# Performance work log

Measured on AMD Instinct MI355X. Metric: run time of the kernel, lower is better.

The kernel has to match this reference:

```python
import math
import jax, jax.numpy as jnp
from jax import lax

D_MODEL = 1024
BATCH = 8
SEQ = 2048
DEPTH = 4
DEC_BATCH = 128
DEC_SEQ = 4
PAST_LEN = 8192

W_A = D_MODEL // 2
POOL_WINDOWS = (2, 4, 8, 16)
POOL_GROUP = W_A // len(POOL_WINDOWS)
POOL_BUF = max(POOL_WINDOWS) - 1
HEAD_DIM = 64
N_HEADS = (D_MODEL // 2) // HEAD_DIM
KV_HEADS = 2
Q_PER_KV = N_HEADS // KV_HEADS
W_B = N_HEADS * HEAD_DIM
KV_W = KV_HEADS * HEAD_DIM
WINDOW = 128
BLOCK = WINDOW
ROT_DIM = HEAD_DIM // 4
ROPE_THETA = 500000.0
W_C = D_MODEL // 2
SSM_CH = 16
SSM_GROUPS = W_C // SSM_CH
SSM_STATE = 64
N_BRANCH = 3
D_FF = -(-(8 * D_MODEL // 3) // 256) * 256
EPS = 1e-6
IN_SPLITS = (W_A, W_A + W_B, W_A + W_B + KV_W, W_A + W_B + 2 * KV_W, W_A + W_B + 2 * KV_W + W_C)
IN_COLS = W_A + W_B + 2 * KV_W + W_C + N_BRANCH * D_MODEL


def _rmsnorm(x, g):
    xf = x.astype(jnp.float32)
    r = lax.rsqrt(jnp.mean(xf * xf, axis=-1, keepdims=True) + EPS)
    return (xf * r).astype(x.dtype) * g


def _rope(x, pos):
    f32 = jnp.float32
    inv = ROPE_THETA ** (-jnp.arange(0, ROT_DIM, 2, dtype=f32) / ROT_DIM)
    ang = pos.astype(f32)[:, None] * inv[None, :]
    cos = jnp.cos(ang)[None, :, None, :]
    sin = jnp.sin(ang)[None, :, None, :]
    xr = x[..., :ROT_DIM].astype(f32)
    x1, x2 = xr[..., : ROT_DIM // 2], xr[..., ROT_DIM // 2:]
    rot = jnp.concatenate([x1 * cos - x2 * sin, x2 * cos + x1 * sin], axis=-1).astype(x.dtype)
    return jnp.concatenate([rot, x[..., ROT_DIM:]], axis=-1)


def _sink_attend(s, mask, sinks, v, eq_pv):
    s = jnp.where(mask, s, -jnp.inf)
    sk = sinks.astype(jnp.float32).reshape(KV_HEADS, Q_PER_KV, 1, 1)
    m = jnp.maximum(jnp.max(s, axis=-1, keepdims=True), sk)
    p = jnp.exp(s - m)
    den = jnp.sum(p, axis=-1, keepdims=True) + jnp.exp(sk - m)
    return jnp.einsum(eq_pv, (p / den).astype(v.dtype), v)


def _swa_prompt(q, k, v, sinks):
    bsz, seq = q.shape[:2]
    nb = seq // BLOCK
    qb = q.reshape(bsz, nb, BLOCK, KV_HEADS, Q_PER_KV, HEAD_DIM)

    def band(t):
        tb = t.reshape(bsz, nb, BLOCK, KV_HEADS, HEAD_DIM)
        prev = jnp.concatenate([jnp.zeros_like(tb[:, :1]), tb[:, :-1]], axis=1)
        return jnp.concatenate([prev, tb], axis=2)

    kb, vb = band(k), band(v)
    s = jnp.einsum("bnqgrd,bnkgd->bngrqk", qb, kb, preferred_element_type=jnp.float32) * (HEAD_DIM ** -0.5)
    qi = jnp.arange(BLOCK)[:, None]
    kj = jnp.arange(2 * BLOCK)[None, :]
    diff = BLOCK + qi - kj
    in_band = (diff >= 0) & (diff < WINDOW)
    blk = jnp.arange(nb)[:, None, None]
    mask = in_band[None] & ((blk > 0) | (kj >= BLOCK)[None])
    mask = mask[None, :, None, None]
    o = _sink_attend(s, mask, sinks, vb, "bngrqk,bnkgd->bnqgrd")
    return o.reshape(bsz, seq, W_B), k[:, -WINDOW:], v[:, -WINDOW:]


def _swa_sample(q, k, v, ck, cv, pos, sinks):
    bsz, t = q.shape[:2]
    wb = ck.shape[1]
    ke = jnp.concatenate([ck, k], axis=1)
    ve = jnp.concatenate([cv, v], axis=1)
    kpos = PAST_LEN - wb + jnp.arange(wb + t, dtype=jnp.int32)
    diff = pos[:, None] - kpos[None, :]
    mask = (diff >= 0) & (diff < WINDOW)
    qg = q.reshape(bsz, t, KV_HEADS, Q_PER_KV, HEAD_DIM)
    s = jnp.einsum("bqgrd,bkgd->bgrqk", qg, ke, preferred_element_type=jnp.float32) * (HEAD_DIM ** -0.5)
    o = _sink_attend(s, mask, sinks, ve, "bgrqk,bkgd->bqgrd")
    return o.reshape(bsz, t, W_B), ke[:, -wb:], ve[:, -wb:]


def _pool_mix(xa, prev, pos, pool_w, pool_scale):
    t = xa.shape[1]
    xe = jnp.concatenate([prev, xa], axis=1)
    cs = jnp.cumsum(xe.astype(jnp.float32), axis=1)
    cs = jnp.concatenate([jnp.zeros_like(cs[:, :1]), cs], axis=1)
    end = cs[:, POOL_BUF + 1:]
    outs = []
    for g, w in enumerate(POOL_WINDOWS):
        lo, hi = g * POOL_GROUP, (g + 1) * POOL_GROUP
        start = cs[:, POOL_BUF + 1 - w: POOL_BUF + 1 - w + t, lo:hi]
        cnt = jnp.minimum(pos + 1, w).astype(jnp.float32)[None, :, None]
        d = ((end[..., lo:hi] - start) / cnt - xa[..., lo:hi].astype(jnp.float32)).astype(xa.dtype)
        outs.append(d @ pool_w[g])
    y = jnp.concatenate(outs, axis=-1) * pool_scale
    return y, xe[:, -POOL_BUF:]


def _lin_combine(left, right):
    return (left[0] * right[0], right[0] * left[1] + right[1])


def _s5(u, h0_re, h0_im, a_re, a_im, log_dt, b_re, b_im, c_re, c_im, d, w_glu):
    f32 = jnp.float32
    bsz, t = u.shape[:2]
    uf = u.astype(f32).reshape(bsz, t, SSM_GROUPS, SSM_CH)
    a = lax.complex(a_re.astype(f32), a_im.astype(f32))
    dt = jnp.exp(log_dt.astype(f32))[:, None]
    a_bar = jnp.exp(a * dt)
    b = lax.complex(b_re.astype(f32), b_im.astype(f32))
    b_bar = ((a_bar - 1.0) / a)[..., None] * b
    drive = jnp.einsum("gpc,btgc->btgp", b_bar, uf.astype(jnp.complex64))
    h0 = lax.complex(h0_re.astype(f32), h0_im.astype(f32))
    drive = drive.at[:, 0].add(a_bar[None] * h0)
    decay = jnp.broadcast_to(a_bar, drive.shape)
    _, h = lax.associative_scan(_lin_combine, (decay, drive), axis=1)
    cm = lax.complex(c_re.astype(f32), c_im.astype(f32))
    y = jnp.einsum("gcp,btgp->btgc", cm, h).real + d.astype(f32).reshape(SSM_GROUPS, SSM_CH) * uf
    y = jax.nn.gelu(y.reshape(bsz, t, W_C)).astype(u.dtype)
    y = y * jax.nn.sigmoid(y @ w_glu)
    h_last = h[:, -1]
    return y, h_last.real.astype(h0_re.dtype), h_last.imag.astype(h0_re.dtype)


def _layer(x, c, pos, win_k, win_v, pool_prev, h0_re, h0_im, lp):
    bsz, t, _ = x.shape
    if pool_prev is None:
        pool_prev = jnp.zeros((bsz, POOL_BUF, W_A), x.dtype)
        h0_re = jnp.zeros((bsz, SSM_GROUPS, SSM_STATE), x.dtype)
        h0_im = jnp.zeros((bsz, SSM_GROUPS, SSM_STATE), x.dtype)
    mod = jax.nn.silu(c) @ lp["w_ada"] + lp["b_ada"]
    sh1, sc1, g1, sh2, sc2, g2 = [m[:, None, :] for m in jnp.split(mod, 6, axis=-1)]
    h = _rmsnorm(x, lp["norm1_g"]) * (1.0 + sc1) + sh1
    z = h @ lp["w_in"]
    xa, q, k, v, u, gates = jnp.split(z, list(IN_SPLITS), axis=-1)
    q = _rope(q.reshape(bsz, t, N_HEADS, HEAD_DIM), pos)
    k = _rope(k.reshape(bsz, t, KV_HEADS, HEAD_DIM), pos)
    v = v.reshape(bsz, t, KV_HEADS, HEAD_DIM)
    ya, pool_new = _pool_mix(xa, pool_prev, pos, lp["pool_w"], lp["pool_scale"])
    if win_k is None:
        yb, k_new, v_new = _swa_prompt(q, k, v, lp["attn_sinks"])
    else:
        yb, k_new, v_new = _swa_sample(q, k, v, win_k, win_v, pos, lp["attn_sinks"])
    yc, hre, him = _s5(u, h0_re, h0_im, lp["ssm_a_re"], lp["ssm_a_im"], lp["ssm_log_dt"], lp["ssm_b_re"],
                       lp["ssm_b_im"], lp["ssm_c_re"], lp["ssm_c_im"], lp["ssm_d"], lp["w_glu"])
    ga, gb, gc = jnp.split(jax.nn.sigmoid(gates), N_BRANCH, axis=-1)
    merged = ga * (ya @ lp["w_branch_a"]) + gb * (yb @ lp["w_branch_b"]) + gc * (yc @ lp["w_branch_c"])
    x = x + g1 * (merged @ lp["w_out"])
    h2 = _rmsnorm(x, lp["norm2_g"]) * (1.0 + sc2) + sh2
    a_up, b_up = jnp.split(h2 @ lp["w_ffn_in"], 2, axis=-1)
    x = x + g2 * ((jax.nn.silu(a_up) * b_up) @ lp["w_ffn_out"])
    return x, k_new, v_new, pool_new, hre, him


def setup_inputs(seed: int = 0) -> dict:
    key = jax.random.key(seed)
    ks = iter(jax.random.split(key, 48))
    f32 = jnp.float32

    def nrm(shape, s=1.0):
        return s * jax.random.normal(next(ks), shape, f32)

    L, D = DEPTH, D_MODEL
    win = min(WINDOW, PAST_LEN)
    n_idx = jnp.arange(SSM_STATE, dtype=f32)
    return {
        "x_prompt": nrm((BATCH, SEQ, D)),
        "x_sample": nrm((DEC_BATCH, DEC_SEQ, D)),
        "cache_win_k": nrm((L, DEC_BATCH, win, KV_HEADS, HEAD_DIM)),
        "cache_win_v": nrm((L, DEC_BATCH, win, KV_HEADS, HEAD_DIM)),
        "state_pool": nrm((L, DEC_BATCH, POOL_BUF, W_A)),
        "state_ssm_re": nrm((L, DEC_BATCH, SSM_GROUPS, SSM_STATE), 0.5),
        "state_ssm_im": nrm((L, DEC_BATCH, SSM_GROUPS, SSM_STATE), 0.5),
        "c_prompt": nrm((BATCH, D)),
        "c_sample": nrm((DEC_BATCH, D)),
        "norm1_g": 1.0 + nrm((L, D), 0.05),
        "norm2_g": 1.0 + nrm((L, D), 0.05),
        "w_ada": nrm((L, D, 6 * D), 0.5 * D ** -0.5),
        "b_ada": nrm((L, 6 * D), 0.02),
        "w_in": nrm((L, D, IN_COLS), D ** -0.5),
        "pool_w": nrm((L, len(POOL_WINDOWS), POOL_GROUP, POOL_GROUP), POOL_GROUP ** -0.5),
        "pool_scale": 1.0 + nrm((L, W_A), 0.1),
        "attn_sinks": nrm((L, N_HEADS), 0.5),
        "ssm_a_re": -0.5 * jnp.exp(nrm((L, SSM_GROUPS, SSM_STATE), 0.05)),
        "ssm_a_im": math.pi * n_idx + nrm((L, SSM_GROUPS, SSM_STATE), 0.05),
        "ssm_log_dt": jax.random.uniform(next(ks), (L, SSM_GROUPS), f32, math.log(1e-3), math.log(1e-1)),
        "ssm_b_re": nrm((L, SSM_GROUPS, SSM_STATE, SSM_CH), (2 * SSM_CH) ** -0.5),
        "ssm_b_im": nrm((L, SSM_GROUPS, SSM_STATE, SSM_CH), (2 * SSM_CH) ** -0.5),
        "ssm_c_re": nrm((L, SSM_GROUPS, SSM_CH, SSM_STATE), SSM_STATE ** -0.5),
        "ssm_c_im": nrm((L, SSM_GROUPS, SSM_CH, SSM_STATE), SSM_STATE ** -0.5),
        "ssm_d": nrm((L, W_C)),
        "w_glu": nrm((L, W_C, W_C), W_C ** -0.5),
        "w_branch_a": nrm((L, W_A, D), W_A ** -0.5),
        "w_branch_b": nrm((L, W_B, D), W_B ** -0.5),
        "w_branch_c": nrm((L, W_C, D), W_C ** -0.5),
        "w_out": nrm((L, D, D), D ** -0.5),
        "w_ffn_in": nrm((L, D, 2 * D_FF), D ** -0.5),
        "w_ffn_out": nrm((L, D_FF, D), D_FF ** -0.5),
        "final_norm_g": 1.0 + nrm((D,), 0.05),
    }


def reference(x_prompt, x_sample, cache_win_k, cache_win_v, state_pool, state_ssm_re, state_ssm_im,
              c_prompt, c_sample, norm1_g, norm2_g, w_ada, b_ada, w_in, pool_w, pool_scale, attn_sinks,
              ssm_a_re, ssm_a_im, ssm_log_dt, ssm_b_re, ssm_b_im, ssm_c_re, ssm_c_im, ssm_d, w_glu,
              w_branch_a, w_branch_b, w_branch_c, w_out, w_ffn_in, w_ffn_out, final_norm_g):
    pos_p = jnp.arange(x_prompt.shape[1], dtype=jnp.int32)
    pos_s = PAST_LEN + jnp.arange(x_sample.shape[1], dtype=jnp.int32)
    hp, hs = x_prompt, x_sample
    pk, pv, ppool, pre, pim = [], [], [], [], []
# ... rest of the reference not shown
```

## Files before the change

### kernel.hip

```cpp
#include <hip/hip_runtime.h>
#include <hip/hip_cooperative_groups.h>
#include <cstdio>
#include <cstdint>
#include <cmath>
namespace cg = cooperative_groups;

#ifndef MK_MULTI
#define MK_MULTI 0
#endif

__device__ __forceinline__ int lane_id_v() { int l; asm volatile("v_mbcnt_lo_u32_b32 %0, -1, 0\n\tv_mbcnt_hi_u32_b32 %0, -1, %0" : "=v"(l)); return l; }
__device__ __forceinline__ float shx(float v, int mask, int lane) { return __builtin_bit_cast(float, __builtin_amdgcn_ds_bpermute((lane ^ mask) << 2, __builtin_bit_cast(int, v))); }

__device__ __forceinline__ float shx32(float v, int upper  ) { const unsigned x = __builtin_bit_cast(unsigned, v); auto r = __builtin_amdgcn_permlane32_swap(x, x, false, false); return __builtin_bit_cast(float, upper ? r[0] : r[1]); }
__device__ __forceinline__ float shx16(float v, int odd  ) { const unsigned x = __builtin_bit_cast(unsigned, v); auto r = __builtin_amdgcn_permlane16_swap(x, x, false, false); return __builtin_bit_cast(float, odd ? r[0] : r[1]); }

namespace cfg {
constexpr int D = 1024, MP = 16384, MS = 512, M = MP + MS, SEQ = 2048, NBAT = 136, DEPTH = 4;
constexpr int IN_COLS = 4864, DFF = 2816, NMOD = 6 * D * DEPTH;
constexpr size_t OFF_Y = 0;
constexpr size_t OFF_KP = (size_t)M * D;
constexpr size_t OFF_VP = OFF_KP + (size_t)4 * 8 * 128 * 128;
constexpr size_t OFF_PP = OFF_VP + (size_t)4 * 8 * 128 * 128;
constexpr size_t OFF_SRP = OFF_PP + (size_t)4 * 8 * 15 * 512;
// ... 108 lines not shown
                            if (!isv && (wc & 1) == 0) {
                                const int tix = row < cfg::MP ? (row & 2047) : 2048 + (row & 3);
                                const f32x4 cs = *(const f32x4*)(ropec + tix * 8 + 4 * n), sn = *(const f32x4*)(ropes + tix * 8 + 4 * n);
#pragma unroll
                                for (int i = 0; i < 4; ++i) { const float p = shx16(v[i], fq & 1); const float rv = v[i] * cs[i] + (fq == 0 ? -p : p) * sn[i]; v[i] = fq < 2 ? rv : v[i]; }
                            }
                            if (pn < 4) st_bf4(Q + (size_t)row * 512 + (pn - 2) * 256 + tc, v);
                            else { st_bf4((bj == 0 ? KB : VB) + (size_t)row * 128 + (tc & 127), v);
                                bool w = false; size_t o = 0;
                                if (row < cfg::MP) { const int t = row & 2047; if (t >= 1920) { w = true; o = (bj == 0 ? cfg::OFF_KP : cfg::OFF_VP) + ((size_t)(layer * 8 + (row >> 11)) * 128 + (t - 1920)) * 128 + (tc & 127); } }
                                else { const int rs = row - cfg::MP; w = true; o = (bj == 0 ? cfg::OFF_KS : cfg::OFF_VS) + ((size_t)(layer * 128 + (rs >> 2)) * 128 + 124 + (rs & 3)) * 128 + (tc & 127); }
                                if (w) *(f32x4*)(out + o) = v; }
                        }
                        else if (pn < 7) { *(f32x4*)(U + (size_t)row * 512 + (pn - 5) * 256 + tc) = v; }
                        else { f32x4 s; s[0] = sigm(v[0]); s[1] = sigm(v[1]); s[2] = sigm(v[2]); s[3] = sigm(v[3]); st_bf4(GT + (size_t)row * 3072 + (pn - 7) * 256 + tc, s); }
                    } }
    }
};

struct EpiGlu {
    static constexpr bool PERM = true, AFTER_DRAIN = false;
    const bf16_t* YC0; bf16_t* YC;
    __device__ __forceinline__ void operator()(const f32x4 (&acc)[2][2][4][2], const Unit& u, int wr, int wc, int fr, int fq) const {
#pragma unroll
        for (int ai = 0; ai < 2; ++ai)
#pragma unroll
            for (int m = 0; m < 4; ++m) { const int row = u.pm * 256 + ai * 128 + wr * 64 + m * 16 + fr;
#pragma unroll
                for (int bj = 0; bj < 2; ++bj)
#pragma unroll
                    for (int n = 0; n < 2; ++n) { const int col = u.pn * 256 + bj * 128 + wc * 32 + 8 * fq + 4 * n; const f32x4 v = acc[ai][bj][m][n];
                        const f32x4 y0 = ld_bf4(YC0 + (size_t)row * 512 + col); f32x4 o;
#pragma unroll
                        for (int i = 0; i < 4; ++i) o[i] = y0[i] * sigm(v[i]);
                        st_bf4(YC + (size_t)row * 512 + col, o); } }
    }
};

struct EpiMerge {
    static constexpr bool PERM = true, AFTER_DRAIN = false;
    const bf16_t* GT; float* M32; bf16_t* M16;
    __device__ __forceinline__ void operator()(const f32x4 (&acc)[2][2][4][2], const Unit& u, int wr, int wc, int fr, int fq) const {
        const int br = u.pm / 66, pm = u.pm - br * 66, pn = u.pn & 3;
        if (br > 0) asm volatile("s_waitcnt vmcnt(0)" ::: "memory");
#pragma unroll
        for (int ai = 0; ai < 2; ++ai)
#pragma unroll
            for (int m = 0; m < 4; ++m) { const int row = pm * 256 + ai * 128 + wr * 64 + m * 16 + fr;
#pragma unroll
                for (int bj = 0; bj < 2; ++bj)
#pragma unroll
                    for (int n = 0; n < 2; ++n) { const int col = pn * 256 + bj * 128 + wc * 32 + 8 * fq + 4 * n; const f32x4 v = acc[ai][bj][m][n];
                        const f32x4 g = ld_bf4(GT + (size_t)row * 3072 + br * 1024 + col);
                        float* mp = M32 + (size_t)row * 1024 + col;
                        if (br == 0) { *(f32x4*)mp = g * v; }
                        else if (br == 1) { *(f32x4*)mp = *(const f32x4*)mp + g * v; }
                        else { st_bf4(M16 + (size_t)row * 1024 + col, *(const f32x4*)mp + g * v); } } }
    }
};

struct EpiRes {
    static constexpr bool PERM = true, AFTER_DRAIN = false;
    const float* xin; float* X; const float* MODG;
    __device__ __forceinline__ void operator()(const f32x4 (&acc)[2][2][4][2], const Unit& u, int wr, int wc, int fr, int fq) const {
        const float* gp = MODG + (size_t)(u.pm >> 3) * cfg::NMOD + u.pn * 256 + wc * 32 + 8 * fq;
        f32x4 g[2][2];
#pragma unroll
        for (int bj = 0; bj < 2; ++bj)
#pragma unroll
            for (int n = 0; n < 2; ++n) g[bj][n] = *(const f32x4*)(gp + bj * 128 + n * 4);
#pragma unroll
        for (int ai = 0; ai < 2; ++ai)
#pragma unroll
            for (int m = 0; m < 4; ++m) { const int row = u.pm * 256 + ai * 128 + wr * 64 + m * 16 + fr;
#pragma unroll
                for (int bj = 0; bj < 2; ++bj)
#pragma unroll
                    for (int n = 0; n < 2; ++n) { const size_t o = (size_t)row * 1024 + u.pn * 256 + bj * 128 + wc * 32 + 8 * fq + 4 * n;
                        *(f32x4*)(X + o) = *(const f32x4*)(xin + o) + g[bj][n] * acc[ai][bj][m][n]; } }
    }
};

struct EpiPart {
    static constexpr bool PERM = true, AFTER_DRAIN = false;
    float* P; const bf16_t* GT; int nks;
    __device__ __forceinline__ void operator()(const f32x4 (&acc)[2][2][4][2], const Unit& u, int wr, int wc, int fr, int fq) const {
        const int br = u.pm / 66, pmr = u.pm - br * 66 - 64, pn = u.pn & 3, slice = br * nks + (u.k0 >> 7);
#pragma unroll
        for (int ai = 0; ai < 2; ++ai)
#pragma unroll
            for (int m = 0; m < 4; ++m) { const int rs = pmr * 256 + ai * 128 + wr * 64 + m * 16 + fr;
#pragma unroll
                for (int bj = 0; bj < 2; ++bj)
#pragma unroll
                    for (int n = 0; n < 2; ++n) { const int col = pn * 256 + bj * 128 + wc * 32 + 8 * fq + 4 * n; f32x4 v = acc[ai][bj][m][n];
                        if (GT) v = v * ld_bf4(GT + (size_t)(cfg::MP + rs) * 3072 + br * 1024 + col);
                        *(f32x4*)(P + ((size_t)slice * 512 + rs) * 1024 + col) = v; } }
    }
};

struct EpiFfn {
    static constexpr bool PERM = true, AFTER_DRAIN = false;
    bf16_t* ACT;
    __device__ __forceinline__ void operator()(const f32x4 (&acc)[2][2][4][2], const Unit& u, int wr, int wc, int fr, int fq) const {
#pragma unroll
        for (int ai = 0; ai < 2; ++ai)
#pragma unroll
            for (int m = 0; m < 4; ++m) { const int row = u.pm * 256 + ai * 128 + wr * 64 + m * 16 + fr;
#pragma unroll
                for (int n = 0; n < 2; ++n) { const int col = u.pn * 128 + wc * 32 + 8 * fq + 4 * n; const f32x4 a = acc[ai][0][m][n], b = acc[ai][1][m][n]; f32x4 o;
// ... 213 lines not shown
        __builtin_amdgcn_s_waitcnt(0);
        unsigned nloc = b.st[0], nx = b.st[1];
        if (nloc == 0u) { xcd_barrier_complete(bar, b.x, nloc, nx); b.st[0] = nloc; b.st[1] = nx; }
        const unsigned old = xb_add(&bar[XB_XSUB(b.x)], 1u);
        const unsigned gen = old / nloc;
        if (old + 1u == (gen + 1u) * nloc) {
            __builtin_amdgcn_fence(__ATOMIC_RELEASE, "agent");
            asm volatile("s_waitcnt vmcnt(0)" ::: "memory");
            const unsigned og = xb_add(&bar[XB_TOP], 1u);
            const unsigned tg = og / nx;
            if (og + 1u == (tg + 1u) * nx) xb_add(&bar[XB_TOPGEN], 1u);
            else XB_SPIN(xb_ld(&bar[XB_TOPGEN]) == tg, bar);
            __builtin_amdgcn_fence(__ATOMIC_ACQUIRE, "agent");
            xb_add(&bar[XB_XGEN(b.x)], 1u);
            asm volatile("s_waitcnt vmcnt(0)" ::: "memory");
        } else {
            XB_SPIN(xb_ld(&bar[XB_XGEN(b.x)]) == gen, bar);
            __builtin_amdgcn_fence(__ATOMIC_ACQUIRE, "agent");
            asm volatile("s_waitcnt vmcnt(0)" ::: "memory");
        }
    }
    __syncthreads();
}

#ifndef MIXM
#define MIXM 0
#endif
#ifndef SYNC2
#define SYNC2 0
#endif
#ifndef REPM
#define REPM 0
#endif
#ifndef GM
#define GM 0xff
#endif
#ifndef PHM
#define PHM 0xff
#endif
struct Args { const float* in[33]; float* out; unsigned char* ws; unsigned long long rfix[8]; int ph_lo, ph_hi; };
typedef const Args __attribute__((address_space(4)))* ArgsP;

DI void tr_item(const float* W, int K, int N, bf16_t* WT, int k0, int n0, int drow0, LAS float* scr, int lane) {
#pragma unroll 8
    for (int i = 0; i < 32; ++i) { const int kk = 2 * i + (lane >> 5); scr[kk * 33 + (lane & 31)] = W[(size_t)(k0 + kk) * N + n0 + (lane & 31)]; }
    asm volatile("s_waitcnt lgkmcnt(0)" ::: "memory");
    const int c = lane & 7;
#pragma unroll
    for (int j = 0; j < 4; ++j) { const int n = (lane >> 3) + 8 * j; const LAS float* s = scr + (8 * c) * 33 + n;
        u32x4 o; o.x = cvt_pk_bf16(s[0 * 33], s[1 * 33]); o.y = cvt_pk_bf16(s[2 * 33], s[3 * 33]); o.z = cvt_pk_bf16(s[4 * 33], s[5 * 33]); o.w = cvt_pk_bf16(s[6 * 33], s[7 * 33]);
        *(u32x4*)(WT + (size_t)(drow0 + n) * K + k0 + 8 * c) = o; }
    asm volatile("s_waitcnt lgkmcnt(0)" ::: "memory");
}
#define FOLD_LD(dst, ii) do { const float* pr_ = Pw + ((size_t)g * 128 + ((k0 & 127) + 2 * (ii) + hi)) * 128 + jc * 32; _Pragma("unroll") for (int j4 = 0; j4 < 8; ++j4) dst[j4] = *(const f32x4*)(pr_ + 4 * j4); } while (0)
#define FOLD_FMA(src, ii) do { float acc = 0.f; _Pragma("unroll") for (int j4 = 0; j4 < 8; ++j4) acc += src[j4][0] * w[4 * j4] + src[j4][1] * w[4 * j4 + 1] + src[j4][2] * w[4 * j4 + 2] + src[j4][3] * w[4 * j4 + 3]; \
        LAS float* sp = scr + (2 * (ii) + hi) * 33 + nn; if (jc == 0) *sp = acc; else *sp += acc; } while (0)
DI void fold_item(const float* Pw  , const float* Sc  , const float* Wa  , bf16_t* WT  , int k0, int n0, LAS float* scr, int lane) {
    const int g = k0 >> 7, nn = lane & 31, hi = lane >> 5;
    for (int jc = 0; jc < 4; ++jc) {
        float w[32];
#pragma unroll
        for (int jj = 0; jj < 32; ++jj) { const int j = g * 128 + jc * 32 + jj; w[jj] = Sc[j] * Wa[(size_t)j * 1024 + n0 + nn]; }
        f32x4 pa[8], pb[8];
        FOLD_LD(pa, 0);
#pragma unroll 1
        for (int i = 0; i < 16; i += 2) { FOLD_LD(pb, i + 1); FOLD_FMA(pa, i); if (i + 2 < 16) FOLD_LD(pa, i + 2); FOLD_FMA(pb, i + 1); }
    }
    asm volatile("s_waitcnt lgkmcnt(0)" ::: "memory");
    { const int c = lane & 3, n0l = lane >> 2;
#pragma unroll
      for (int j = 0; j < 2; ++j) { const int n = n0l + 16 * j; const LAS float* s = scr + (8 * c) * 33 + n;
          u32x4 o; o.x = cvt_pk_bf16(s[0 * 33], s[1 * 33]); o.y = cvt_pk_bf16(s[2 * 33], s[3 * 33]); o.z = cvt_pk_bf16(s[4 * 33], s[5 * 33]); o.w = cvt_pk_bf16(s[6 * 33], s[7 * 33]);
          *(u32x4*)(WT + (size_t)(n0 + n) * 512 + k0 + 8 * c) = o; } }
    asm volatile("s_waitcnt lgkmcnt(0)" ::: "memory");
}
DI void sincos_frac(float f  , float& c, float& s) { s = __builtin_amdgcn_sinf(f); c = __builtin_amdgcn_cosf(f); }

DI void convert_layer(ArgsP a, int l, LAS float* scr, int gw, int NGW, int lane) {
    unsigned char* ws = a->ws;
    constexpr int I_IN = 16 * 152, I_GLU = 8 * 16, I_BR = 8 * 32, I_OUT = 16 * 32, I_FI = 16 * 176, I_FO = 44 * 32, I_FOLD = 16 * 32;
    constexpr int PER_L = I_IN + I_GLU + 2 * I_BR + I_OUT + I_FI + I_FO + I_FOLD;
    for (int it = gw; it < PER_L; it += NGW) {
        int r = it;
        if (r < I_FOLD) { fold_item(a->in[14] + (size_t)l * 4 * 128 * 128, a->in[15] + l * 512, a->in[26] + (size_t)l * 512 * 1024, (bf16_t*)(ws + WS_WBR) + (size_t)l * 3072 * 512, (r >> 5) * 32, (r & 31) * 32, scr, lane); continue; } r -= I_FOLD;
        if (r < I_IN) { const int kb = r / 152, nb = r % 152; tr_item(a->in[13] + (size_t)l * 1024 * IN_COLS, 1024, IN_COLS, (bf16_t*)(ws + WS_WIN) + (size_t)l * IN_COLS * 1024, kb * 64, nb * 32, nb * 32, scr, lane); continue; } r -= I_IN;
        if (r < I_GLU) { const int kb = r / 16, nb = r % 16; tr_item(a->in[25] + (size_t)l * 512 * 512, 512, 512, (bf16_t*)(ws + WS_WGLU) + (size_t)l * 512 * 512, kb * 64, nb * 32, nb * 32, scr, lane); continue; } r -= I_GLU;
        if (r < I_BR) { const int kb = r / 32, nb = r % 32; tr_item(a->in[27] + (size_t)l * 512 * 1024, 512, 1024, (bf16_t*)(ws + WS_WBR) + (size_t)l * 3072 * 512, kb * 64, nb * 32, 1024 + nb * 32, scr, lane); continue; } r -= I_BR;
        if (r < I_BR) { const int kb = r / 32, nb = r % 32; tr_item(a->in[28] + (size_t)l * 512 * 1024, 512, 1024, (bf16_t*)(ws + WS_WBR) + (size_t)l * 3072 * 512, kb * 64, nb * 32, 2048 + nb * 32, scr, lane); continue; } r -= I_BR;
        if (r < I_OUT) { const int kb = r / 32, nb = r % 32; tr_item(a->in[29] + (size_t)l * 1024 * 1024, 1024, 1024, (bf16_t*)(ws + WS_WOUT) + (size_t)l * 1024 * 1024, kb * 64, nb * 32, nb * 32, scr, lane); continue; } r -= I_OUT;
        if (r < I_FI) { const int kb = r / 176, nb = r % 176; const int n0 = nb * 32, half = n0 / DFF, j = n0 - half * DFF;
            tr_item(a->in[30] + (size_t)l * 1024 * 2 * DFF, 1024, 2 * DFF, (bf16_t*)(ws + WS_WFI) + (size_t)l * 2 * DFF * 1024, kb * 64, n0, 256 * (j >> 7) + 128 * half + (j & 127), scr, lane); continue; } r -= I_FI;
        { const int kb = r / 32, nb = r % 32; tr_item(a->in[31] + (size_t)l * DFF * 1024, DFF, 1024, (bf16_t*)(ws + WS_WFO) + (size_t)l * 1024 * DFF, kb * 64, nb * 32, nb * 32, scr, lane); }
    }
}
DI void prologue(ArgsP a, LAS unsigned char* lds, int tid) {
    const int lane = tid & 63, wave = tid >> 6;
    const int gw = blockIdx.x * 8 + wave, NGW = gridDim.x * 8;
    const int gt = blockIdx.x * 512 + tid, NT = gridDim.x * 512;
    unsigned char* ws = a->ws;
    LAS float* scr = (LAS float*)(lds + wave * 16384);
    constexpr int I_ADA = 16 * 192;
    for (int it = gw; it < 4 * I_ADA; it += NGW) { const int l = it & 3, r = it >> 2, kb = r / 192, nb = r % 192;
        tr_item(a->in[11] + (size_t)l * 1024 * 6144, 1024, 6144, (bf16_t*)(ws + WS_GT), kb * 64, nb * 32, l * 6144 + nb * 32, scr, lane); }
    for (int l = 0; l < DEPTH; ++l) convert_layer(a, l, scr, (gw + l * (NGW / 4)) % NGW, NGW, lane);
    { bf16_t* CA = (bf16_t*)(ws + WS_CA);
      for (int i = gt; i < 256 * 1024; i += NT) { const int r = i >> 10, c = i & 1023; float v = 0.f;
          if (r < 8) v = a->in[7][r * 1024 + c]; else if (r < NBAT) v = a->in[8][(r - 8) * 1024 + c];
          CA[i] = (bf16_t)f2bf(v * sigm(v)); } }
    { float* rc = (float*)(ws + WS_TAB + TB_ROPEC); float* rs = (float*)(ws + WS_TAB + TB_ROPES);
      for (int i = gt; i < 2052 * 8; i += NT) { const int ti = i >> 3, j = i & 7; const int pos = ti < 2048 ? ti : 8192 + (ti - 2048);
          const unsigned long long fx = (unsigned long long)pos * a->rfix[j];
          float c, s; sincos_frac((float)(unsigned)(fx >> 40) * 5.9604644775390625e-08f, c, s); rc[i] = c; rs[i] = s; } }
    { float* AB = (float*)(ws + WS_TAB + TB_ABAR); float* AB256 = (float*)(ws + WS_TAB + TB_ABAR256); bf16_t* BBF = (bf16_t*)(ws + WS_TAB + TB_BBF);
      for (int i = gt; i < 4 * 32 * 64; i += NT) { const int lg = i >> 6, p = i & 63;
          const float dt = expf(a->in[19][lg]); const float ar = a->in[17][i], ai = a->in[18][i];
          const float x = ar * dt; const float yt = ai * dt * 0.15915494309189535f;
          float c, s; sincos_frac(yt, c, s); float ch, sh; sincos_frac(0.5f * yt, ch, sh);
          const float em1 = x * (1.f + x * (0.5f + x * (0.16666667f + x * (0.041666668f + x * 0.0083333338f))));
          const float ex = 1.f + em1;
          const float abr = ex * c, abi = ex * s;
          const float nr = em1 * c - (sh + sh) * sh, ni = abi;
          const float den = 1.f / (ar * ar + ai * ai);
          const float cr = (nr * ar + ni * ai) * den, ci = (ni * ar - nr * ai) * den;
          AB[2 * i] = abr; AB[2 * i + 1] = abi;
          float pr = abr, pi = abi;
#pragma unroll
          for (int k = 0; k < 8; ++k) { const float t = pr * pr - pi * pi; pi = (pr + pr) * pi; pr = t; }
          AB256[2 * i] = pr; AB256[2 * i + 1] = pi;
          const float* br = a->in[20] + (size_t)i * 16; const float* bi = a->in[21] + (size_t)i * 16;
          const int st = p >> 5;
#pragma unroll
          for (int half = 0; half < 2; ++half) { u32x4 ore, oim; unsigned* pre = (unsigned*)&ore; unsigned* pim = (unsigned*)&oim; (void)pre; (void)pim;
              float vr[8], vi[8];
#pragma unroll
              for (int j = 0; j < 8; ++j) { const float b_r = br[half * 8 + j], b_i = bi[half * 8 + j]; vr[j] = cr * b_r - ci * b_i; vi[j] = cr * b_i + ci * b_r; }
              ore.x = cvt_pk_bf16(vr[0], vr[1]); ore.y = cvt_pk_bf16(vr[2], vr[3]); ore.z = cvt_pk_bf16(vr[4], vr[5]); ore.w = cvt_pk_bf16(vr[6], vr[7]);
              oim.x = cvt_pk_bf16(vi[0], vi[1]); oim.y = cvt_pk_bf16(vi[2], vi[3]); oim.z = cvt_pk_bf16(vi[4], vi[5]); oim.w = cvt_pk_bf16(vi[6], vi[7]);
              *(u32x4*)(BBF + (((size_t)lg * 4 + 0 + st) * 64 + half * 32 + (p & 31)) * 8) = ore;
              *(u32x4*)(BBF + (((size_t)lg * 4 + 2 + st) * 64 + half * 32 + (p & 31)) * 8) = oim; } } }
    { bf16_t* CF = (bf16_t*)(ws + WS_TAB + TB_CF);
      for (int i = gt; i < 4 * 32 * 4 * 64; i += NT) { const int ln = i & 63, ks = (i >> 6) & 3, lg = i >> 8; const int c = ln & 15, quad = ln >> 4;
          float v[8];
#pragma unroll
          for (int j = 0; j < 8; ++j) { const int k = ks * 32 + quad * 8 + j; v[j] = k < 64 ? a->in[22][((size_t)lg * 16 + c) * 64 + k] : -a->in[23][((size_t)lg * 16 + c) * 64 + (k - 64)]; }
          u32x4 o; o.x = cvt_pk_bf16(v[0], v[1]); o.y = cvt_pk_bf16(v[2], v[3]); o.z = cvt_pk_bf16(v[4], v[5]); o.w = cvt_pk_bf16(v[6], v[7]);
          *(u32x4*)(CF + (size_t)i * 8) = o; } }
    { for (int i = gt; i < 4 * 128 * 124 * 32; i += NT) { const int c4 = i & 31, j = (i >> 5) % 124, lb = (i >> 5) / 124;
          *(f32x4*)(a->out + OFF_KS + ((size_t)lb * 128 + j) * 128 + c4 * 4) = *(const f32x4*)(a->in[2] + ((size_t)lb * 128 + j + 4) * 128 + c4 * 4);
          *(f32x4*)(a->out + OFF_VS + ((size_t)lb * 128 + j) * 128 + c4 * 4) = *(const f32x4*)(a->in[3] + ((size_t)lb * 128 + j + 4) * 128 + c4 * 4); }
      for (int i = gt; i < 4 * 128 * 11 * 128; i += NT) { const int c4 = i & 127, j = (i >> 7) % 11, lb = (i >> 7) / 11;
          *(f32x4*)(a->out + OFF_PS + ((size_t)lb * 15 + j) * 512 + c4 * 4) = *(const f32x4*)(a->in[4] + ((size_t)lb * 15 + j + 4) * 512 + c4 * 4); } }
}

DI void norm_phase(const float* xp, const float* xs, const float* gvec, const float* MODL  , int sc_off, bf16_t* H, int tid,
                   const float* P, int nparts, const float* pgate, float* X) {
    const int lane = tid & 63, gw = blockIdx.x * 8 + (tid >> 6), NGW = gridDim.x * 8;
    for (int it = gw; it < M; it += NGW) {
// ... 251 lines not shown
          for (int st = 0; st < 2; ++st) { const float er = Es[(w * 4 + st) * 32 + (lane & 31)], ei = Es[(w * 4 + 2 + st) * 32 + (lane & 31)];
              const float nr = pr[st] * hre[st] - pi[st] * him[st] + er, ni = pr[st] * him[st] + pi[st] * hre[st] + ei; hre[st] = nr; him[st] = ni; } } }
    for (int tl = 0; tl < 8; ++tl) s5_tile<true>(K, U, rowb + tl * 32, g, 8, 32, hre, him, Hs, dvec, YC0, lane);
    if (wave == 7 && lane < 32) {
#pragma unroll
        for (int st = 0; st < 2; ++st) { a->out[OFF_SRP + ((size_t)(l * 8 + b) * 32 + g) * 64 + st * 32 + lane] = hre[st]; a->out[OFF_SIP + ((size_t)(l * 8 + b) * 32 + g) * 64 + st * 32 + lane] = him[st]; } }
    __syncthreads();
}
DI void s5_sample_task(LAS unsigned char* lds, int task, int l, ArgsP a, const float* U, bf16_t* YC0, int tid) {
    const int bs = task >> 5, g = task & 31, lg = l * 32 + g, wave = tid >> 6, lane = tid & 63;
    LAS bf16_t* Hs = (LAS bf16_t*)(lds + wave * 8704);
    S5C K; s5_load_consts(K, a->ws, lg, lane);
    const size_t so = ((size_t)(l * 128 + bs) * 32 + g) * 64;
    float hre[2], him[2];
#pragma unroll
    for (int st = 0; st < 2; ++st) { hre[st] = a->in[5][so + st * 32 + (lane & 31)]; him[st] = a->in[6][so + st * 32 + (lane & 31)]; }
    s5_tile<true>(K, U, MP + bs * 4, g, 1, 4, hre, him, Hs, a->in[24] + l * 512 + g * 16, YC0, lane);
    if (lane < 32) {
#pragma unroll
        for (int st = 0; st < 2; ++st) { a->out[OFF_SRS + so + st * 32 + lane] = hre[st]; a->out[OFF_SIS + so + st * 32 + lane] = him[st]; } }
}

DI void mixers_phase(ArgsP a, LAS unsigned char* lds, int l, int tid) {
    unsigned char* ws = a->ws;
    const float* XA = (const float*)(ws + WS_XA); const float* U = (const float*)(ws + WS_U);
    const bf16_t* Q = (const bf16_t*)(ws + WS_Q); const bf16_t* KB = (const bf16_t*)(ws + WS_K); const bf16_t* VB = (const bf16_t*)(ws + WS_V);
    bf16_t* Dm = (bf16_t*)(ws + WS_DYY); bf16_t* YB = Dm + (size_t)M * 512; bf16_t* YC0 = (bf16_t*)(ws + WS_YC0);
    const int wave = tid >> 6, lane = tid & 63, gw = blockIdx.x * 8 + wave, NGW = gridDim.x * 8;
    for (int rp = 0; rp < 1 + ((MIXM >> 0) & 1); ++rp) for (int u = blockIdx.x; u < 256; u += gridDim.x) attn_prompt_unit(lds, u, Q, KB, VB, YB, a->in[16] + l * 8, tid);
    for (int rp = 0; rp < 1 + ((MIXM >> 1) & 1); ++rp) for (int t = blockIdx.x; t < 256; t += gridDim.x) s5_prompt_task(lds, t, l, a, U, YC0, tid);
    for (int rp = 0; rp < 1 + ((MIXM >> 2) & 1); ++rp) for (int t = gw; t < 4096; t += NGW) s5_sample_task(lds, t, l, a, U, YC0, tid);
    __syncthreads();
    for (int rp = 0; rp < 1 + ((MIXM >> 3) & 1); ++rp) for (int t = gw; t < 1024; t += NGW) attn_sample_task(lds + wave * 4096, t, l, a, Q, YB, lane);
    for (int rp = 0; rp < 1 + ((MIXM >> 4) & 1); ++rp) pool_phase(a, l, XA, Dm, tid);
}

__global__ void __launch_bounds__(512, 2) mega(Args a_unused) {
    extern __shared__ __attribute__((aligned(16))) unsigned char lds_raw[];
    LAS unsigned char* lds = (LAS unsigned char*)lds_raw;
    cg::grid_group grid = cg::this_grid();
    const int wave_s = __builtin_amdgcn_readfirstlane((int)threadIdx.x >> 6);
    volatile LAS unsigned* bst = (volatile LAS unsigned*)(lds + 135168);
    if (threadIdx.x < 2) bst[threadIdx.x] = 0u;
    __syncthreads();
    XcdBarrier xbar = xcd_barrier_post((unsigned*)(((ArgsP)__builtin_amdgcn_kernarg_segment_ptr())->ws), bst);
    const int ph_lo = ((ArgsP)__builtin_amdgcn_kernarg_segment_ptr())->ph_lo, ph_hi = ((ArgsP)__builtin_amdgcn_kernarg_segment_ptr())->ph_hi;
    for (int ph = ph_lo; ph < ph_hi; ++ph) {
        const int kk9 = (ph - 2) % 9;
        const int cls = ph == 0 ? 0 : ph == 1 ? 1 : ph == NPHASE - 1 ? 10 : (kk9 == 0 || kk9 == 6) ? 2 : kk9 == 1 ? 3 : kk9 == 2 ? 4 : kk9 == 3 ? 5 : kk9 == 4 ? 6 : kk9 == 5 ? 7 : kk9 == 7 ? 8 : 9;
        const int nrep = 1 + ((REPM >> cls) & 1);
        for (int rep = 0; rep < nrep; ++rep) {
        ArgsP a = (ArgsP)__builtin_amdgcn_kernarg_segment_ptr(); asm volatile("" : "+s"(a));
        int G = gridDim.x, c = blockIdx.x; asm volatile("" : "+s"(G), "+s"(c));
        unsigned char* ws = a->ws;
        float* X = a->out;
        float* MOD = (float*)(ws + WS_MOD);
        bf16_t* H = (bf16_t*)(ws + WS_H);
        if (ph == 0) { if (PHM & 1) prologue(a, lds, (wave_s * 64 + lane_id_v())); }
        else if (ph == 1) { if (PHM & 4) {
            pg8::Gemm g{(const bf16_t*)(ws + WS_CA), (const bf16_t*)(ws + WS_GT), 256, NMOD, 1024}; pg8::StaticOrder S; S.init(256, NMOD, G, c);
            pg8::EpiMod E{MOD, a->in[12]};
            pg8::gemm_phase<pg8::EpiMod, pg8::StaticOrder, true, true>(lds, g, S, E, wave_s * 64 + lane_id_v()); }
        } else if (ph == NPHASE - 1) norm_phase(X, X, a->in[32], MOD, 0, nullptr, (wave_s * 64 + lane_id_v()), (const float*)(ws + WS_DYY), 22, MOD + 3 * 6144 + 5120, X);
        else {
            const int l = (ph - 2) / 9, k = (ph - 2) % 9;
            const float* xp = l == 0 ? a->in[0] : X; const float* xs = l == 0 ? a->in[1] - (size_t)MP * 1024 : X;
            if (k == 0) norm_phase(xp, xs, a->in[9] + l * 1024, MOD + l * 6144, 1024, H, (wave_s * 64 + lane_id_v()), (const float*)(ws + WS_DYY), l == 0 ? 0 : 22, MOD + (l - 1) * 6144 + 5120, X);
            else if (k == 1) { if (GM & 1) {
                pg8::Gemm g{H, (const bf16_t*)(ws + WS_WIN) + (size_t)l * IN_COLS * 1024, M, IN_COLS, 1024}; pg8::StaticOrder S; S.init(M, IN_COLS, G, c);
                pg8::EpiIn E{(float*)(ws + WS_XA), (float*)(ws + WS_U), (bf16_t*)(ws + WS_Q), (bf16_t*)(ws + WS_K), (bf16_t*)(ws + WS_V), (bf16_t*)(ws + WS_GT),
                             (const float*)(ws + WS_TAB + TB_ROPEC), (const float*)(ws + WS_TAB + TB_ROPES), a->out, l};
                pg8::gemm_phase<pg8::EpiIn, pg8::StaticOrder, true, true>(lds, g, S, E, wave_s * 64 + lane_id_v()); }
            } else if (k == 2) { if (PHM & 2) mixers_phase(a, lds, l, (wave_s * 64 + lane_id_v())); }
            else if (k == 3) { if (GM & 2) {
                pg8::Gemm g{(const bf16_t*)(ws + WS_YC0), (const bf16_t*)(ws + WS_WGLU) + (size_t)l * 512 * 512, M, 512, 512}; pg8::StaticOrder S; S.init(M, 512, G, c);
                pg8::EpiGlu E{(const bf16_t*)(ws + WS_YC0), (bf16_t*)(ws + WS_DYY) + (size_t)2 * M * 512};
                pg8::gemm_phase<pg8::EpiGlu, pg8::StaticOrder, true, true>(lds, g, S, E, wave_s * 64 + lane_id_v()); }
            } else if (k == 4) { if (GM & 4) {
                { pg8::Gemm g{(const bf16_t*)(ws + WS_DYY), (const bf16_t*)(ws + WS_WBR) + (size_t)l * 3072 * 512, 3 * M, 3072, 512, 0, 0}; pg8::BranchOrder S{G, c};
                  pg8::EpiMerge E{(const bf16_t*)(ws + WS_GT), (float*)(ws + WS_XA), H};
                  pg8::gemm_phase<pg8::EpiMerge, pg8::BranchOrder, true, true>(lds, g, S, E, wave_s * 64 + lane_id_v()); }
                { pg8::Gemm g{(const bf16_t*)(ws + WS_DYY), (const bf16_t*)(ws + WS_WBR) + (size_t)l * 3072 * 512, 3 * M, 3072, 128, 512, 512}; pg8::SplitOrder S{G, c, 4, 3};
                  pg8::EpiPart E{(float*)(ws + WS_Q), (const bf16_t*)(ws + WS_GT), 4};
                  pg8::gemm_phase<pg8::EpiPart, pg8::SplitOrder, true, true>(lds, g, S, E, wave_s * 64 + lane_id_v()); } }
            } else if (k == 5) { if (GM & 8) {
                { pg8::Gemm g{H, (const bf16_t*)(ws + WS_WOUT) + (size_t)l * 1024 * 1024, MP, 1024, 1024, 0, 0}; pg8::StaticOrder S; S.init(MP, 1024, G, c);
                  pg8::EpiRes E{xp, rep ? (float*)(ws + WS_XA) : X, MOD + l * 6144 + 2048};
                  pg8::gemm_phase<pg8::EpiRes, pg8::StaticOrder, true, true>(lds, g, S, E, wave_s * 64 + lane_id_v()); }
                for (int j = c; j < 64; j += G) { const int ks = j & 7, pmr = j >> 5; const float* Pm = (const float*)(ws + WS_Q);
                    for (int e2 = wave_s * 64 + lane_id_v(); e2 < 256 * 32; e2 += 512) { const int rs = pmr * 256 + (e2 >> 5), c4 = ks * 128 + (e2 & 31) * 4; f32x4 s = {0.f, 0.f, 0.f, 0.f};
#pragma unroll
                        for (int p = 0; p < 12; ++p) s += *(const f32x4*)(Pm + ((size_t)p * 512 + rs) * 1024 + c4);
                        st_bf4(H + (size_t)(MP + rs) * 1024 + c4, s); } }
                asm volatile("s_waitcnt vmcnt(0)" ::: "memory"); __syncthreads();
                { pg8::Gemm g{H, (const bf16_t*)(ws + WS_WOUT) + (size_t)l * 1024 * 1024, M, 1024, 128, 1024, 1024}; pg8::SplitOrder S{G, c, 8, 1};
                  pg8::EpiPart E{(float*)(ws + WS_YC0), nullptr, 8};
                  pg8::gemm_phase<pg8::EpiPart, pg8::SplitOrder, true, true>(lds, g, S, E, wave_s * 64 + lane_id_v()); } }
            } else if (k == 6) norm_phase(X, xs, a->in[10] + l * 1024, MOD + l * 6144 + 3072, 1024, H, (wave_s * 64 + lane_id_v()), (const float*)(ws + WS_YC0), 8, MOD + l * 6144 + 2048, X);
            else if (k == 7) { if (GM & 16) {
                pg8::Gemm g{H, (const bf16_t*)(ws + WS_WFI) + (size_t)l * 2 * DFF * 1024, M, 2 * DFF, 1024}; pg8::StaticOrder S; S.init(M, 2 * DFF, G, c);
                pg8::EpiFfn E{(bf16_t*)(ws + WS_GT)};
                pg8::gemm_phase<pg8::EpiFfn, pg8::StaticOrder, true, true>(lds, g, S, E, wave_s * 64 + lane_id_v()); }
            } else if (GM & 32) {
                { pg8::Gemm g{(const bf16_t*)(ws + WS_GT), (const bf16_t*)(ws + WS_WFO) + (size_t)l * 1024 * DFF, MP, 1024, DFF, 0, 0}; pg8::StaticOrder S; S.init(MP, 1024, G, c);
                  pg8::EpiRes E{X, rep ? (float*)(ws + WS_XA) : X, MOD + l * 6144 + 5120};
                  pg8::gemm_phase<pg8::EpiRes, pg8::StaticOrder, true, true>(lds, g, S, E, wave_s * 64 + lane_id_v()); }
                { pg8::Gemm g{(const bf16_t*)(ws + WS_GT), (const bf16_t*)(ws + WS_WFO) + (size_t)l * 1024 * DFF, M, 1024, 128, DFF, DFF}; pg8::SplitOrder S{G, c, 22, 1};
                  pg8::EpiPart E{(float*)(ws + WS_DYY), nullptr, 22};
                  pg8::gemm_phase<pg8::EpiPart, pg8::SplitOrder, true, true>(lds, g, S, E, wave_s * 64 + lane_id_v()); }
            }
        }
        if (REPM && rep + 1 < nrep) __syncthreads();
        }
        if (ph + 1 < ph_hi) { if (SYNC2 == 1 || ph_hi > 1000) grid.sync(); else { XcdBarrier xb = xbar; asm volatile("" : "+s"(xb.x), "+s"(xb.bar));
            xcd_barrier(xb); if (SYNC2 == 2) xcd_barrier(xb); } }
    }
}

extern "C" void kernel_launch(void* const* d_in, const int* in_sizes, int n_in, void* d_out, int out_size, void* d_ws, size_t ws_size, hipStream_t stream) {
    static int grid = 0;
    if (grid == 0) {
        if (n_in != 33 || (size_t)out_size != OUT_TOTAL || ws_size < WS_END) { fprintf(stderr, "kernel_launch: unexpected shapes: n_in %d out %d ws %zu (need %zu)\n", n_in, out_size, ws_size, (size_t)WS_END); grid = -1; return; }
        int dev = 0, cus = 0, per_cu = 0;
        (void)hipGetDevice(&dev); (void)hipDeviceGetAttribute(&cus, hipDeviceAttributeMultiprocessorCount, dev);
        if (hipFuncSetAttribute((const void*)mega, hipFuncAttributeMaxDynamicSharedMemorySize, LDS_BYTES) != hipSuccess) { fprintf(stderr, "kernel_launch: hipFuncSetAttribute failed\n"); grid = -1; return; }
        if (hipOccupancyMaxActiveBlocksPerMultiprocessor(&per_cu, (const void*)mega, 512, LDS_BYTES) != hipSuccess || per_cu < 1) { fprintf(stderr, "kernel_launch: occupancy query says %d\n", per_cu); per_cu = 1; }
        (void)hipGetLastError();
        grid = cus * 1;
        if (grid <= 0) grid = 256;
    }
    if (grid < 0) return;
    Args a{};
    for (int i = 0; i < 33; ++i) a.in[i] = (const float*)d_in[i];
    a.out = (float*)d_out; a.ws = (unsigned char*)d_ws;
    for (int j = 0; j < 8; ++j) a.rfix[j] = (unsigned long long)ldexpl(powl(500000.0L, -(long double)j / 8.0L) / (2.0L * 3.14159265358979323846264338327950288L), 64);
#if MK_MULTI
    for (int ph = 0; ph < NPHASE; ++ph) { a.ph_lo = ph; a.ph_hi = ph + 1; hipLaunchKernelGGL(mega, dim3(grid), dim3(512), LDS_BYTES, stream, a); }
#else
    a.ph_lo = 0; a.ph_hi = NPHASE;
    if (hipMemsetAsync(d_ws, 0, 16384, stream) != hipSuccess) { fprintf(stderr, "kernel_launch: memset failed\n"); return; }
    void* args[] = {&a};
    hipError_t e = hipLaunchCooperativeKernel((const void*)mega, dim3(grid), dim3(512), args, LDS_BYTES, stream);
    if (e != hipSuccess) fprintf(stderr, "kernel_launch: cooperative launch failed: %s (grid %d)\n", hipGetErrorString(e), grid);
#endif
}
```

Measured before the change: 4.471 ms.

## Accumulate branch merge in bf16 and fuse weight-conversion prologue loops

The merge epilogue now accumulates the three gated branch contributions directly in a bf16 buffer rather than going through an fp32 scratch, which halves that read/write traffic but adds repeated bf16 rounding. The weight fold item now covers 64 k-rows per item with a simpler non-double-buffered load loop. The per-layer conversion loops and the adaLN weight transpose are merged into one interleaved work loop across all layers, which should balance the prologue across waves. The intermediate bf16 accumulation could change numerics slightly.

```diff
diff --git a/kernel.hip b/kernel.hip
--- a/kernel.hip
+++ b/kernel.hip
@@ -184,10 +184,8 @@
 #pragma unroll
                     for (int n = 0; n < 2; ++n) { const int col = pn * 256 + bj * 128 + wc * 32 + 8 * fq + 4 * n; const f32x4 v = acc[ai][bj][m][n];
                         const f32x4 g = ld_bf4(GT + (size_t)row * 3072 + br * 1024 + col);
-                        float* mp = M32 + (size_t)row * 1024 + col;
-                        if (br == 0) { *(f32x4*)mp = g * v; }
-                        else if (br == 1) { *(f32x4*)mp = *(const f32x4*)mp + g * v; }
-                        else { st_bf4(M16 + (size_t)row * 1024 + col, *(const f32x4*)mp + g * v); } } }
+                        bf16_t* mp = M16 + (size_t)row * 1024 + col;
+                        if (br == 0) st_bf4(mp, g * v); else st_bf4(mp, ld_bf4(mp) + g * v); } }
     }
 };
 
@@ -507,37 +505,40 @@
         *(u32x4*)(WT + (size_t)(drow0 + n) * K + k0 + 8 * c) = o; }
     asm volatile("s_waitcnt lgkmcnt(0)" ::: "memory");
 }
-#define FOLD_LD(dst, ii) do { const float* pr_ = Pw + ((size_t)g * 128 + ((k0 & 127) + 2 * (ii) + hi)) * 128 + jc * 32; _Pragma("unroll") for (int j4 = 0; j4 < 8; ++j4) dst[j4] = *(const f32x4*)(pr_ + 4 * j4); } while (0)
-#define FOLD_FMA(src, ii) do { float acc = 0.f; _Pragma("unroll") for (int j4 = 0; j4 < 8; ++j4) acc += src[j4][0] * w[4 * j4] + src[j4][1] * w[4 * j4 + 1] + src[j4][2] * w[4 * j4 + 2] + src[j4][3] * w[4 * j4 + 3]; \
-        LAS float* sp = scr + (2 * (ii) + hi) * 33 + nn; if (jc == 0) *sp = acc; else *sp += acc; } while (0)
 DI void fold_item(const float* Pw  , const float* Sc  , const float* Wa  , bf16_t* WT  , int k0, int n0, LAS float* scr, int lane) {
     const int g = k0 >> 7, nn = lane & 31, hi = lane >> 5;
     for (int jc = 0; jc < 4; ++jc) {
         float w[32];
 #pragma unroll
         for (int jj = 0; jj < 32; ++jj) { const int j = g * 128 + jc * 32 + jj; w[jj] = Sc[j] * Wa[(size_t)j * 1024 + n0 + nn]; }
-        f32x4 pa[8], pb[8];
-        FOLD_LD(pa, 0);
 #pragma unroll 1
-        for (int i = 0; i < 16; i += 2) { FOLD_LD(pb, i + 1); FOLD_FMA(pa, i); if (i + 2 < 16) FOLD_LD(pa, i + 2); FOLD_FMA(pb, i + 1); }
+        for (int i = 0; i < 32; ++i) { const float* pr = Pw + ((size_t)g * 128 + ((k0 & 127) + 2 * i + hi)) * 128 + jc * 32; float acc = 0.f;
+#pragma unroll
+            for (int j4 = 0; j4 < 8; ++j4) { const f32x4 p = *(const f32x4*)(pr + 4 * j4);
+                acc += p[0] * w[4 * j4] + p[1] * w[4 * j4 + 1] + p[2] * w[4 * j4 + 2] + p[3] * w[4 * j4 + 3]; }
+            LAS float* sp = scr + (2 * i + hi) * 33 + nn; if (jc == 0) *sp = acc; else *sp += acc; }
     }
     asm volatile("s_waitcnt lgkmcnt(0)" ::: "memory");
-    { const int c = lane & 3, n0l = lane >> 2;
-#pragma unroll
-      for (int j = 0; j < 2; ++j) { const int n = n0l + 16 * j; const LAS float* s = scr + (8 * c) * 33 + n;
-          u32x4 o; o.x = cvt_pk_bf16(s[0 * 33], s[1 * 33]); o.y = cvt_pk_bf16(s[2 * 33], s[3 * 33]); o.z = cvt_pk_bf16(s[4 * 33], s[5 * 33]); o.w = cvt_pk_bf16(s[6 * 33], s[7 * 33]);
-          *(u32x4*)(WT + (size_t)(n0 + n) * 512 + k0 + 8 * c) = o; } }
+    const int c = lane & 7;
+#pragma unroll
+    for (int j = 0; j < 4; ++j) { const int n = (lane >> 3) + 8 * j; const LAS float* s = scr + (8 * c) * 33 + n;
+        u32x4 o; o.x = cvt_pk_bf16(s[0 * 33], s[1 * 33]); o.y = cvt_pk_bf16(s[2 * 33], s[3 * 33]); o.z = cvt_pk_bf16(s[4 * 33], s[5 * 33]); o.w = cvt_pk_bf16(s[6 * 33], s[7 * 33]);
+        *(u32x4*)(WT + (size_t)(n0 + n) * 512 + k0 + 8 * c) = o; }
     asm volatile("s_waitcnt lgkmcnt(0)" ::: "memory");
 }
 DI void sincos_frac(float f  , float& c, float& s) { s = __builtin_amdgcn_sinf(f); c = __builtin_amdgcn_cosf(f); }
 
-DI void convert_layer(ArgsP a, int l, LAS float* scr, int gw, int NGW, int lane) {
+DI void prologue(ArgsP a, LAS unsigned char* lds, int tid) {
+    const int lane = tid & 63, wave = tid >> 6;
+    const int gw = blockIdx.x * 8 + wave, NGW = gridDim.x * 8;
+    const int gt = blockIdx.x * 512 + tid, NT = gridDim.x * 512;
     unsigned char* ws = a->ws;
-    constexpr int I_IN = 16 * 152, I_GLU = 8 * 16, I_BR = 8 * 32, I_OUT = 16 * 32, I_FI = 16 * 176, I_FO = 44 * 32, I_FOLD = 16 * 32;
-    constexpr int PER_L = I_IN + I_GLU + 2 * I_BR + I_OUT + I_FI + I_FO + I_FOLD;
-    for (int it = gw; it < PER_L; it += NGW) {
-        int r = it;
-        if (r < I_FOLD) { fold_item(a->in[14] + (size_t)l * 4 * 128 * 128, a->in[15] + l * 512, a->in[26] + (size_t)l * 512 * 1024, (bf16_t*)(ws + WS_WBR) + (size_t)l * 3072 * 512, (r >> 5) * 32, (r & 31) * 32, scr, lane); continue; } r -= I_FOLD;
+    LAS float* scr = (LAS float*)(lds + wave * 16384);
+    constexpr int I_IN = 16 * 152, I_GLU = 8 * 16, I_BR = 8 * 32, I_OUT = 16 * 32, I_FI = 16 * 176, I_FO = 44 * 32, I_ADA = 16 * 192, I_FOLD = 8 * 32;
+    constexpr int PER_L = I_IN + I_GLU + 2 * I_BR + I_OUT + I_FI + I_FO + I_ADA + I_FOLD;
+    for (int it = gw; it < PER_L * 4; it += NGW) {
+        const int l = it & 3; int r = it >> 2;
+        if (r < I_FOLD) { fold_item(a->in[14] + (size_t)l * 4 * 128 * 128, a->in[15] + l * 512, a->in[26] + (size_t)l * 512 * 1024, (bf16_t*)(ws + WS_WBR) + (size_t)l * 3072 * 512, (r >> 5) * 64, (r & 31) * 32, scr, lane); continue; } r -= I_FOLD;
         if (r < I_IN) { const int kb = r / 152, nb = r % 152; tr_item(a->in[13] + (size_t)l * 1024 * IN_COLS, 1024, IN_COLS, (bf16_t*)(ws + WS_WIN) + (size_t)l * IN_COLS * 1024, kb * 64, nb * 32, nb * 32, scr, lane); continue; } r -= I_IN;
         if (r < I_GLU) { const int kb = r / 16, nb = r % 16; tr_item(a->in[25] + (size_t)l * 512 * 512, 512, 512, (bf16_t*)(ws + WS_WGLU) + (size_t)l * 512 * 512, kb * 64, nb * 32, nb * 32, scr, lane); continue; } r -= I_GLU;
         if (r < I_BR) { const int kb = r / 32, nb = r % 32; tr_item(a->in[27] + (size_t)l * 512 * 1024, 512, 1024, (bf16_t*)(ws + WS_WBR) + (size_t)l * 3072 * 512, kb * 64, nb * 32, 1024 + nb * 32, scr, lane); continue; } r -= I_BR;
@@ -545,19 +546,9 @@
         if (r < I_OUT) { const int kb = r / 32, nb = r % 32; tr_item(a->in[29] + (size_t)l * 1024 * 1024, 1024, 1024, (bf16_t*)(ws + WS_WOUT) + (size_t)l * 1024 * 1024, kb * 64, nb * 32, nb * 32, scr, lane); continue; } r -= I_OUT;
         if (r < I_FI) { const int kb = r / 176, nb = r % 176; const int n0 = nb * 32, half = n0 / DFF, j = n0 - half * DFF;
             tr_item(a->in[30] + (size_t)l * 1024 * 2 * DFF, 1024, 2 * DFF, (bf16_t*)(ws + WS_WFI) + (size_t)l * 2 * DFF * 1024, kb * 64, n0, 256 * (j >> 7) + 128 * half + (j & 127), scr, lane); continue; } r -= I_FI;
-        { const int kb = r / 32, nb = r % 32; tr_item(a->in[31] + (size_t)l * DFF * 1024, DFF, 1024, (bf16_t*)(ws + WS_WFO) + (size_t)l * 1024 * DFF, kb * 64, nb * 32, nb * 32, scr, lane); }
-    }
-}
-DI void prologue(ArgsP a, LAS unsigned char* lds, int tid) {
-    const int lane = tid & 63, wave = tid >> 6;
-    const int gw = blockIdx.x * 8 + wave, NGW = gridDim.x * 8;
-    const int gt = blockIdx.x * 512 + tid, NT = gridDim.x * 512;
-    unsigned char* ws = a->ws;
-    LAS float* scr = (LAS float*)(lds + wave * 16384);
-    constexpr int I_ADA = 16 * 192;
-    for (int it = gw; it < 4 * I_ADA; it += NGW) { const int l = it & 3, r = it >> 2, kb = r / 192, nb = r % 192;
-        tr_item(a->in[11] + (size_t)l * 1024 * 6144, 1024, 6144, (bf16_t*)(ws + WS_GT), kb * 64, nb * 32, l * 6144 + nb * 32, scr, lane); }
-    for (int l = 0; l < DEPTH; ++l) convert_layer(a, l, scr, (gw + l * (NGW / 4)) % NGW, NGW, lane);
+        if (r < I_FO) { const int kb = r / 32, nb = r % 32; tr_item(a->in[31] + (size_t)l * DFF * 1024, DFF, 1024, (bf16_t*)(ws + WS_WFO) + (size_t)l * 1024 * DFF, kb * 64, nb * 32, nb * 32, scr, lane); continue; } r -= I_FO;
+        { const int kb = r / 192, nb = r % 192; tr_item(a->in[11] + (size_t)l * 1024 * 6144, 1024, 6144, (bf16_t*)(ws + WS_GT), kb * 64, nb * 32, l * 6144 + nb * 32, scr, lane); }
+    }
     { bf16_t* CA = (bf16_t*)(ws + WS_CA);
       for (int i = gt; i < 256 * 1024; i += NT) { const int r = i >> 10, c = i & 1023; float v = 0.f;
           if (r < 8) v = a->in[7][r * 1024 + c]; else if (r < NBAT) v = a->in[8][(r - 8) * 1024 + c];
@@ -915,26 +906,27 @@
         for (int rep = 0; rep < nrep; ++rep) {
         ArgsP a = (ArgsP)__builtin_amdgcn_kernarg_segment_ptr(); asm volatile("" : "+s"(a));
         int G = gridDim.x, c = blockIdx.x; asm volatile("" : "+s"(G), "+s"(c));
+        int tid = wave_s * 64 + lane_id_v(); asm volatile("" : "+v"(tid));
         unsigned char* ws = a->ws;
         float* X = a->out;
         float* MOD = (float*)(ws + WS_MOD);
         bf16_t* H = (bf16_t*)(ws + WS_H);
-        if (ph == 0) { if (PHM & 1) prologue(a, lds, (wave_s * 64 + lane_id_v())); }
+        if (ph == 0) { if (PHM & 1) prologue(a, lds, tid); }
         else if (ph == 1) { if (PHM & 4) {
             pg8::Gemm g{(const bf16_t*)(ws + WS_CA), (const bf16_t*)(ws + WS_GT), 256, NMOD, 1024}; pg8::StaticOrder S; S.init(256, NMOD, G, c);
             pg8::EpiMod E{MOD, a->in[12]};
             pg8::gemm_phase<pg8::EpiMod, pg8::StaticOrder, true, true>(lds, g, S, E, wave_s * 64 + lane_id_v()); }
-        } else if (ph == NPHASE - 1) norm_phase(X, X, a->in[32], MOD, 0, nullptr, (wave_s * 64 + lane_id_v()), (const float*)(ws + WS_DYY), 22, MOD + 3 * 6144 + 5120, X);
+        } else if (ph == NPHASE - 1) norm_phase(X, X, a->in[32], MOD, 0, nullptr, tid, (const float*)(ws + WS_DYY), 22, MOD + 3 * 6144 + 5120, X);
         else {
             const int l = (ph - 2) / 9, k = (ph - 2) % 9;
             const float* xp = l == 0 ? a->in[0] : X; const float* xs = l == 0 ? a->in[1] - (size_t)MP * 1024 : X;
-            if (k == 0) norm_phase(xp, xs, a->in[9] + l * 1024, MOD + l * 6144, 1024, H, (wave_s * 64 + lane_id_v()), (const float*)(ws + WS_DYY), l == 0 ? 0 : 22, MOD + (l - 1) * 6144 + 5120, X);
+            if (k == 0) norm_phase(xp, xs, a->in[9] + l * 1024, MOD + l * 6144, 1024, H, tid, (const float*)(ws + WS_DYY), l == 0 ? 0 : 22, MOD + (l - 1) * 6144 + 5120, X);
             else if (k == 1) { if (GM & 1) {
                 pg8::Gemm g{H, (const bf16_t*)(ws + WS_WIN) + (size_t)l * IN_COLS * 1024, M, IN_COLS, 1024}; pg8::StaticOrder S; S.init(M, IN_COLS, G, c);
                 pg8::EpiIn E{(float*)(ws + WS_XA), (float*)(ws + WS_U), (bf16_t*)(ws + WS_Q), (bf16_t*)(ws + WS_K), (bf16_t*)(ws + WS_V), (bf16_t*)(ws + WS_GT),
                              (const float*)(ws + WS_TAB + TB_ROPEC), (const float*)(ws + WS_TAB + TB_ROPES), a->out, l};
                 pg8::gemm_phase<pg8::EpiIn, pg8::StaticOrder, true, true>(lds, g, S, E, wave_s * 64 + lane_id_v()); }
-            } else if (k == 2) { if (PHM & 2) mixers_phase(a, lds, l, (wave_s * 64 + lane_id_v())); }
+            } else if (k == 2) { if (PHM & 2) mixers_phase(a, lds, l, tid); }
             else if (k == 3) { if (GM & 2) {
                 pg8::Gemm g{(const bf16_t*)(ws + WS_YC0), (const bf16_t*)(ws + WS_WGLU) + (size_t)l * 512 * 512, M, 512, 512}; pg8::StaticOrder S; S.init(M, 512, G, c);
                 pg8::EpiGlu E{(const bf16_t*)(ws + WS_YC0), (bf16_t*)(ws + WS_DYY) + (size_t)2 * M * 512};
@@ -959,7 +951,7 @@
                 { pg8::Gemm g{H, (const bf16_t*)(ws + WS_WOUT) + (size_t)l * 1024 * 1024, M, 1024, 128, 1024, 1024}; pg8::SplitOrder S{G, c, 8, 1};
                   pg8::EpiPart E{(float*)(ws + WS_YC0), nullptr, 8};
                   pg8::gemm_phase<pg8::EpiPart, pg8::SplitOrder, true, true>(lds, g, S, E, wave_s * 64 + lane_id_v()); } }
-            } else if (k == 6) norm_phase(X, xs, a->in[10] + l * 1024, MOD + l * 6144 + 3072, 1024, H, (wave_s * 64 + lane_id_v()), (const float*)(ws + WS_YC0), 8, MOD + l * 6144 + 2048, X);
+            } else if (k == 6) norm_phase(X, xs, a->in[10] + l * 1024, MOD + l * 6144 + 3072, 1024, H, tid, (const float*)(ws + WS_YC0), 8, MOD + l * 6144 + 2048, X);
             else if (k == 7) { if (GM & 16) {
                 pg8::Gemm g{H, (const bf16_t*)(ws + WS_WFI) + (size_t)l * 2 * DFF * 1024, M, 2 * DFF, 1024}; pg8::StaticOrder S; S.init(M, 2 * DFF, G, c);
                 pg8::EpiFfn E{(bf16_t*)(ws + WS_GT)};
```

Result: faster. 4.382 ms (-2.0%).
